# Kernel tuning notes

Measured on AMD Instinct MI355X. Metric: run time of the kernel, lower is better.

The kernel has to match this reference:

```python
"""Hybrid autoregressive decoder trunk: DEPTH layers. Each layer has a parallel-head-group token mixer and a SwiGLU channel mixer, both wrapped in sandwich RMSNorm.

The token mixer uses one combined input projection whose columns are split among three head groups:
  A) multi-head latent attention (low-rank q / kv compression, decoupled shared rotary key), causal;
  B) chunked spatial-gating MLP: u * (W_s v + b), with W_s a lower-triangular 128x128 matrix per group inside chunks of 128 positions;
  C) gated short convolution: B * causal_depthwise_conv3(C * h).
The group outputs are RMS-normalised per group, concatenated and passed through one output projection.

Inputs:
  x         (BATCH, SEQ, D_MODEL) float32
  positions (BATCH, SEQ) int32
  per-layer parameters stacked on a leading DEPTH axis
Output: (BATCH, SEQ, D_MODEL).
"""
import jax, jax.numpy as jnp
from jax import lax

D_MODEL = 1024
BATCH = 8
SEQ = 4096
DEPTH = 4

HEAD_DIM = 64
MIX_WIDTH = D_MODEL
MLA_HEADS = MIX_WIDTH // 2 // HEAD_DIM
MLA_WIDTH = MLA_HEADS * HEAD_DIM
NOPE_DIM = HEAD_DIM
ROPE_DIM = HEAD_DIM // 2
V_DIM = HEAD_DIM
Q_RANK = 3 * D_MODEL // 8
KV_RANK = 4 * HEAD_DIM
ROPE_THETA = 10000.0
Q_BLOCK = 128
SG_GROUPS = MIX_WIDTH // 4 // HEAD_DIM
SG_WIDTH = SG_GROUPS * HEAD_DIM
CHUNK = 128
CV_GROUPS = MIX_WIDTH // 4 // HEAD_DIM
CV_WIDTH = CV_GROUPS * HEAD_DIM
CONV_WIDTH = 3
D_FF = ((8 * D_MODEL + 3 * 256 - 1) // (3 * 256)) * 256
EPS = 1e-6
OFF_CQ = 0
OFF_CKV = OFF_CQ + Q_RANK
OFF_KR = OFF_CKV + KV_RANK
OFF_SG = OFF_KR + ROPE_DIM
OFF_CV = OFF_SG + 2 * SG_WIDTH
IN_WIDTH = OFF_CV + 3 * CV_WIDTH


def rms_norm(x, g):
    xf = x.astype(jnp.float32)
    y = xf * lax.rsqrt(jnp.mean(xf * xf, axis=-1, keepdims=True) + EPS)
    return y.astype(x.dtype) * g


def group_layer_norm(x, g, b, groups):
    shp = x.shape
    xf = x.astype(jnp.float32).reshape(shp[:-1] + (groups, shp[-1] // groups))
    mu = jnp.mean(xf, axis=-1, keepdims=True)
    var = jnp.mean(jnp.square(xf - mu), axis=-1, keepdims=True)
    y = ((xf - mu) * lax.rsqrt(var + EPS)).reshape(shp)
    return y.astype(x.dtype) * g + b


def rope_tables(positions):
    inv_freq = 1.0 / (ROPE_THETA ** (jnp.arange(0, ROPE_DIM // 2, dtype=jnp.float32) / (ROPE_DIM // 2)))
    ang = positions.astype(jnp.float32)[..., None] * inv_freq
    return jnp.cos(ang), jnp.sin(ang)


def apply_rope(t, cos, sin):
    tf = t.astype(jnp.float32)
    t1, t2 = jnp.split(tf, 2, axis=-1)
    return jnp.concatenate([t1 * cos - t2 * sin, t2 * cos + t1 * sin], axis=-1).astype(t.dtype)


def causal_latent_attention(q_nope, q_rope, k_nope, k_rope, v):
    b, s, h, _ = q_nope.shape
    nb = s // Q_BLOCK
    scale = (NOPE_DIM + ROPE_DIM) ** -0.5
    kpos = jnp.arange(s)

    def to_blocks(t):
        return jnp.moveaxis(t.reshape((b, nb, Q_BLOCK) + t.shape[2:]), 1, 0)

    def one_block(args):
        qn, qr, i = args
        sc = (jnp.einsum('bqhd,bkhd->bhqk', qn, k_nope)
              + jnp.einsum('bqhd,bkd->bhqk', qr, k_rope)).astype(jnp.float32) * scale
        qpos = i * Q_BLOCK + jnp.arange(Q_BLOCK)
        mask = kpos[None, :] <= qpos[:, None]
        sc = jnp.where(mask, sc, jnp.finfo(jnp.float32).min)
        p = jax.nn.softmax(sc, axis=-1).astype(v.dtype)
        return jnp.einsum('bhqk,bkhd->bqhd', p, v)

    out = lax.map(one_block, (to_blocks(q_nope), to_blocks(q_rope), jnp.arange(nb)))
    return jnp.moveaxis(out, 0, 1).reshape(b, s, h * V_DIM)


def mla_branch(z, cos, sin, q_norm_g, w_uq, kv_norm_g, w_ukv):
    b, s, _ = z.shape
    c_q = rms_norm(z[..., OFF_CQ:OFF_CKV], q_norm_g)
    q = (c_q @ w_uq).reshape(b, s, MLA_HEADS, NOPE_DIM + ROPE_DIM)
    q_nope = q[..., :NOPE_DIM]
    q_rope = apply_rope(q[..., NOPE_DIM:], cos[:, :, None, :], sin[:, :, None, :])
    c_kv = rms_norm(z[..., OFF_CKV:OFF_KR], kv_norm_g)
    kv = (c_kv @ w_ukv).reshape(b, s, MLA_HEADS, NOPE_DIM + V_DIM)
    k_nope, v = kv[..., :NOPE_DIM], kv[..., NOPE_DIM:]
    k_rope = apply_rope(z[..., OFF_KR:OFF_SG], cos, sin)
    return causal_latent_attention(q_nope, q_rope, k_nope, k_rope, v)


def sgu_branch(z, sg_ln_g, sg_ln_b, w_sp, b_sp):
    b, s, _ = z.shape
    uv = jax.nn.gelu(z[..., OFF_SG:OFF_CV])
    u, v = uv[..., :SG_WIDTH], uv[..., SG_WIDTH:]
    v = group_layer_norm(v, sg_ln_g, sg_ln_b, SG_GROUPS)
    vc = v.reshape(b, s // CHUNK, CHUNK, SG_GROUPS, HEAD_DIM)
    w_causal = w_sp * jnp.tril(jnp.ones((CHUNK, CHUNK), w_sp.dtype))
    mixed = jnp.einsum('gts,bcsge->bctge', w_causal, vc) + jnp.swapaxes(b_sp, 0, 1)[:, :, None]
    return u * mixed.reshape(b, s, SG_WIDTH)


def conv_branch(z, conv_w):
    gate_b = z[..., OFF_CV:OFF_CV + CV_WIDTH]
    gate_c = z[..., OFF_CV + CV_WIDTH:OFF_CV + 2 * CV_WIDTH]
    h = z[..., OFF_CV + 2 * CV_WIDTH:IN_WIDTH]
    y = gate_c * h
    yp = jnp.pad(y, ((0, 0), (CONV_WIDTH - 1, 0), (0, 0)))
    s = y.shape[1]
    conv = yp[:, 0:s] * conv_w[0] + yp[:, 1:s + 1] * conv_w[1] + yp[:, 2:s + 2] * conv_w[2]
    return gate_b * conv


def setup_inputs(seed: int = 0) -> dict:
    key = jax.random.key(seed)
    ks = jax.random.split(key, 24)
    L, D = DEPTH, D_MODEL

    def nrm(k, shape, fan_in):
        return jax.random.normal(k, shape, jnp.float32) * fan_in ** -0.5

    def gain(k, shape):
        return 1.0 + 0.05 * jax.random.normal(k, shape, jnp.float32)

    x = jax.random.normal(ks[0], (BATCH, SEQ, D), jnp.float32)
    offsets = jax.random.randint(ks[1], (BATCH, 1), 0, 1024, dtype=jnp.int32)
    positions = (offsets + jnp.arange(SEQ, dtype=jnp.int32)[None, :]).astype(jnp.int32)
    return {
        "x": x,
        "positions": positions,
        "mix_pre_g": gain(ks[2], (L, D)),
        "mix_post_g": gain(ks[3], (L, D)),
        "ffn_pre_g": gain(ks[4], (L, D)),
        "ffn_post_g": gain(ks[5], (L, D)),
        "w_in": nrm(ks[6], (L, D, IN_WIDTH), D),
        "q_norm_g": gain(ks[7], (L, Q_RANK)),
        "w_uq": nrm(ks[8], (L, Q_RANK, MLA_HEADS * (NOPE_DIM + ROPE_DIM)), Q_RANK),
        "kv_norm_g": gain(ks[9], (L, KV_RANK)),
        "w_ukv": nrm(ks[10], (L, KV_RANK, MLA_HEADS * (NOPE_DIM + V_DIM)), KV_RANK),
        "sg_ln_g": gain(ks[11], (L, SG_WIDTH)),
        "sg_ln_b": 0.02 * jax.random.normal(ks[12], (L, SG_WIDTH), jnp.float32),
        "w_sp": nrm(ks[13], (L, SG_GROUPS, CHUNK, CHUNK), CHUNK),
        "b_sp": gain(ks[14], (L, SG_GROUPS, CHUNK)),
        "conv_w": nrm(ks[15], (L, CONV_WIDTH, CV_WIDTH), CONV_WIDTH),
        "out_norm_g": gain(ks[16], (L, MIX_WIDTH)),
        "w_out": nrm(ks[17], (L, MIX_WIDTH, D), MIX_WIDTH),
        "w_gate": nrm(ks[18], (L, D, D_FF), D),
        "w_up": nrm(ks[19], (L, D, D_FF), D),
        "w_down": nrm(ks[20], (L, D_FF, D), D_FF),
    }


def reference(x, positions, mix_pre_g, mix_post_g, ffn_pre_g, ffn_post_g, w_in, q_norm_g, w_uq,
              kv_norm_g, w_ukv, sg_ln_g, sg_ln_b, w_sp, b_sp, conv_w, out_norm_g, w_out,
              w_gate, w_up, w_down):
    cos, sin = rope_tables(positions)
    a_end = MLA_WIDTH
    s_end = MLA_WIDTH + SG_WIDTH
    for l in range(DEPTH):
        h = rms_norm(x, mix_pre_g[l])
        z = h @ w_in[l]
        y_a = mla_branch(z, cos, sin, q_norm_g[l], w_uq[l], kv_norm_g[l], w_ukv[l])
        y_b = sgu_branch(z, sg_ln_g[l], sg_ln_b[l], w_sp[l], b_sp[l])
        y_c = conv_branch(z, conv_w[l])
        g = out_norm_g[l]
        mix = jnp.concatenate([rms_norm(y_a, g[:a_end]),
                               rms_norm(y_b, g[a_end:s_end]),
                               rms_norm(y_c, g[s_end:])], axis=-1)
        x = x + rms_norm(mix @ w_out[l], mix_post_g[l])
        h = rms_norm(x, ffn_pre_g[l])
        f = (jax.nn.silu(h @ w_gate[l]) * (h @ w_up[l])) @ w_down[l]
        x = x + rms_norm(f, ffn_post_g[l])
    return x
```

## Files before the change

### kernel.hip

```cpp
#include <hip/hip_runtime.h>
#include <hip/hip_cooperative_groups.h>
#include <cstdio>
#include <cstdint>
#include <cmath>
namespace cg = cooperative_groups;
namespace pg8 {
#define PG8_LAS __attribute__((address_space(3)))
typedef unsigned short bf16_t;
typedef short bf16x8 __attribute__((ext_vector_type(8)));
typedef float f32x4 __attribute__((ext_vector_type(4)));
typedef unsigned u32x4 __attribute__((ext_vector_type(4)));
constexpr int BM = 256, BK = 64, HALF = 128, HTB = HALF * BK * 2  , STAGE_BYTES = 8 * HTB, NXCD = 8, WGM = 8;

__host__ __device__ __forceinline__ int lds_byte(int r, int c) { const int st = (r >> 4) * 2 + (c >> 5), rr = r & 15, cc = c & 31, ob = rr * 64 + cc * 2; return st * 1024 + (ob ^ (((ob >> 9) & 1) << 5)); }
__host__ __device__ __forceinline__ void stage_rc(int b, int& R, int& C) { const int st = b / 1024, sb = b % 1024, swz = sb ^ (((sb >> 9) & 1) << 5); R = (st >> 1) * 16 + swz / 64; C = (st & 1) * 32 + (swz % 64) / 2; }
__host__ __device__ __forceinline__ int perm32(int rho) { const int n = rho >> 4, i = rho & 15; return 8 * (i >> 2) + 4 * n + (i & 3); }

struct Unit { int pm, pn; };
struct Gemm { const bf16_t* A; const bf16_t* Bt; int M, N, K; };

struct StaticOrder {
    int nM, nN, nwg, G, c;
    __host__ __device__ void init(int M, int N, int G_, int c_) { nM = M / BM; nN = N / BM; nwg = nM * nN; G = G_; c = c_; }
    __host__ __device__ bool next(int i, Unit& u) const {
// ... 335 lines not shown
    bf16_t* F; float* SS; const float* SSA;
    __device__ __forceinline__ void operator()(ACC_T, const pg8::Unit& u, int wr, int wc, int fr_, int fq_) const {
        const int fr = opq(fr_), fq = opq(fq_);
        const int rbase = u.pm * 256 + wr * 64 + fr, cl = u.pn * 256 + wc * 32 + 8 * fq;
#pragma unroll
        for (int ai = 0; ai < 2; ++ai)
#pragma unroll
            for (int m = 0; m < 4; ++m) { const int row = rbase + 128 * ai + 16 * m; float s = 0.f; float ra = 1.f;
                if (ROWSCALE) { const float* sp = SSA + (size_t)row * 16; ra = __builtin_amdgcn_rsqf((sum4(*(const f32x4*)sp) + sum4(*(const f32x4*)(sp + 4))) * (1.f / 512.f) + EPS); }
#pragma unroll
                for (int bj = 0; bj < 2; ++bj) { const f32x4 v0 = acc[ai][bj][m][0] * ra, v1 = acc[ai][bj][m][1] * ra; s += dot4(v0) + dot4(v1);
                    u32x4 w; w.x = pkbf(v0[0], v0[1]); w.y = pkbf(v0[2], v0[3]); w.z = pkbf(v1[0], v1[1]); w.w = pkbf(v1[2], v1[3]);
                    *(u32x4*)(F + (size_t)row * DM + 128 * bj + cl) = w; }
                s += __shfl_xor(s, 16); s += __shfl_xor(s, 32);
                if (fq == 0) SS[(size_t)row * 16 + 4 * u.pn + wc] = s; asm volatile("" ::: "memory"); }
    }
};

struct EpiGU {
    static constexpr bool PERM = true, AFTER_DRAIN = false;
    bf16_t* HM; const float* RS;
    __device__ __forceinline__ void operator()(ACC_T, const pg8::Unit& u, int wr, int wc, int fr_, int fq_) const {
        const int fr = opq(fr_), fq = opq(fq_);
        const int rbase = u.pm * 256 + wr * 64 + fr, cb = u.pn * 128 + wc * 32 + 8 * fq;
#pragma unroll
        for (int ai = 0; ai < 2; ++ai)
#pragma unroll
            for (int m = 0; m < 4; ++m) { const int row = rbase + 128 * ai + 16 * m; const float rx = RS[row]; float o[8];
#pragma unroll
                for (int n = 0; n < 2; ++n) { const f32x4 g = acc[ai][0][m][n] * rx, up = acc[ai][1][m][n] * rx;
#pragma unroll
                    for (int j = 0; j < 4; ++j) o[4 * n + j] = silu_f(g[j]) * up[j]; }
                u32x4 w; w.x = pkbf(o[0], o[1]); w.y = pkbf(o[2], o[3]); w.z = pkbf(o[4], o[5]); w.w = pkbf(o[6], o[7]);
                *(u32x4*)(HM + (size_t)row * DFF + cb) = w; asm volatile("" ::: "memory"); }
    }
};

__device__ __forceinline__ void conv_item(const float* src, int ldsrc, const float* gain, int k0, bf16_t* dst, int K, LAS float* scr, int lane) {
    float v[32];
    if (src) { const float* sp = src + (size_t)(k0 + (lane >> 5)) * ldsrc + (lane & 31);
#pragma unroll
        for (int i = 0; i < 32; ++i) v[i] = sp[(size_t)(2 * i) * ldsrc];
    } else {
#pragma unroll
        for (int i = 0; i < 32; ++i) v[i] = 0.f;
    }
#pragma unroll
    for (int i = 0; i < 32; ++i) scr[(2 * i + (lane >> 5)) * 33 + (lane & 31)] = v[i];
    asm volatile("s_waitcnt lgkmcnt(0)" ::: "memory");
    const int c = lane & 7;
    f32x4 g0 = (f32x4){1.f, 1.f, 1.f, 1.f}, g1 = g0;
    if (gain) { g0 = *(const f32x4*)(gain + k0 + 8 * c); g1 = *(const f32x4*)(gain + k0 + 8 * c + 4); }
#pragma unroll
    for (int j = 0; j < 4; ++j) { const int n = (lane >> 3) + 8 * j; const LAS float* t = scr + (8 * c) * 33 + n;
        u32x4 o; o.x = pkbf(t[0 * 33] * g0[0], t[1 * 33] * g0[1]); o.y = pkbf(t[2 * 33] * g0[2], t[3 * 33] * g0[3]); o.z = pkbf(t[4 * 33] * g1[0], t[5 * 33] * g1[1]); o.w = pkbf(t[6 * 33] * g1[2], t[7 * 33] * g1[3]);
        *(u32x4*)(dst + (size_t)n * K + k0 + 8 * c) = o; }
    asm volatile("s_waitcnt lgkmcnt(0)" ::: "memory");
}
__device__ __forceinline__ int zcol_of_block(int nb) {
    const int tile = nb >> 3, q = nb & 7;
    switch (tile) {
        case 0: return 32 * nb;
        case 1: return q < 4 ? 256 + 32 * q : (q == 4 ? 640 : -1);
        case 2: return 384 + 32 * q;
        case 3: return 672 + 32 * q;
        case 4: return 928 + 64 * (q & 3) + 32 * (q >> 2);
        case 5: return q < 4 ? 1440 + 32 * q : 1696 + 32 * (q - 4);
        case 6: return q < 4 ? 1568 + 32 * q : 1824 + 32 * (q - 4);
        default: return 1184 + 32 * q;
    }
}
constexpr int IT_IN = 64 * 16, IT_UQ = 24 * 6, IT_UKV = 32 * 4, IT_OUT = 32 * 16, IT_GU = 176 * 16, IT_DN = 32 * 44, IT_LAYER = IT_IN + IT_UQ + IT_UKV + IT_OUT + IT_GU + IT_DN;

__device__ __forceinline__ void p0_prologue(const Params& P, LAS unsigned char* lds) {
    const int tid = TID_OPQ(), lane = tid & 63, wid = tid >> 6;
    const int gw = blockIdx.x * NWAVES + wid, NGW = gridDim.x * NWAVES;
    LAS float* scr = (LAS float*)(lds + wid * 16384);
    bf16_t* W = (bf16_t*)(P.ws + WS_W);
    for (int it = gw; it < IT_LAYER * DEPTH; it += NGW) {
        const int l = it / IT_LAYER; int r = it - l * IT_LAYER; bf16_t* Wl = W + (size_t)l * WE_LAYER;
        if (r < IT_IN) { const int nb = r >> 4, kb = r & 15, zc = zcol_of_block(nb);
            conv_item(zc >= 0 ? P.w_in + (size_t)l * DM * INW + zc : nullptr, INW, P.mix_pre_g + l * DM, 64 * kb, Wl + WE_IN + (size_t)(32 * nb) * DM, DM, scr, lane); continue; } r -= IT_IN;
        if (r < IT_UQ) { const int nb = r / 6, kb = r - 6 * nb;
            conv_item(P.w_uq + (size_t)l * QR * 768 + 32 * nb, 768, P.q_norm_g + l * QR, 64 * kb, Wl + WE_UQ + (size_t)(32 * nb) * QR, QR, scr, lane); continue; } r -= IT_UQ;
        if (r < IT_UKV) { const int nb = r >> 2, kb = r & 3;
            conv_item(P.w_ukv + (size_t)l * KVR * 1024 + 32 * nb, 1024, P.kv_norm_g + l * KVR, 64 * kb, Wl + WE_UKV + (size_t)(32 * nb) * KVR, KVR, scr, lane); continue; } r -= IT_UKV;
        if (r < IT_OUT) { const int nb = r >> 4, kb = r & 15;
            conv_item(P.w_out + (size_t)l * DM * DM + 32 * nb, DM, P.out_norm_g + l * DM, 64 * kb, Wl + WE_OUT + (size_t)(32 * nb) * DM, DM, scr, lane); continue; } r -= IT_OUT;
        if (r < IT_GU) { const int nb = r >> 4, kb = r & 15, tile = nb >> 3, q = nb & 7;
            const float* src = (q < 4 ? P.w_gate : P.w_up) + (size_t)l * DM * DFF + 128 * tile + 32 * (q & 3);
            conv_item(src, DFF, P.ffn_pre_g + l * DM, 64 * kb, Wl + WE_GU + (size_t)(32 * nb) * DM, DM, scr, lane); continue; } r -= IT_GU;
        { const int nb = r / 44, kb = r - 44 * nb;
            conv_item(P.w_down + (size_t)l * DFF * DM + 32 * nb, DM, nullptr, 64 * kb, Wl + WE_DN + (size_t)(32 * nb) * DFF, DFF, scr, lane); }
    }
    const int gt = blockIdx.x * NTHR + tid, NGT = gridDim.x * NTHR;
    for (int i = gt; i < DEPTH * 4 * 128 * 128; i += NGT) { const int l = i >> 16, rem = i & 65535, t = (rem >> 7) & 127, s = rem & 127;
        W[(size_t)l * WE_LAYER + WE_WC + rem] = (s <= t) ? f2bf(P.w_sp[i]) : (bf16_t)0; }
    float* CS = (float*)(P.ws + WS_CS);
    for (int i = gt; i < TT * 16; i += NGT) { const int row = i >> 4, k = i & 15; const double rev = (double)P.pos[row] * P.inv_rev[k]; const float fr = (float)(rev - rint(rev));
        CS[(size_t)row * 32 + k] = __builtin_amdgcn_cosf(fr); CS[(size_t)row * 32 + 16 + k] = __builtin_amdgcn_sinf(fr); }
    bf16_t* H = (bf16_t*)(P.ws + WS_H); float* RSp = (float*)(P.ws + WS_RS);
    for (int row = 2 * gw; row < TT; row += 2 * NGW) { f32x4 v[2][4]; float ssq[2];
#pragma unroll
        for (int i = 0; i < 2; ++i) { const float* xr = P.x + (size_t)(row + i) * DM + 4 * lane;
#pragma unroll
            for (int j = 0; j < 4; ++j) v[i][j] = *(const f32x4*)(xr + 256 * j); }
#pragma unroll
        for (int i = 0; i < 2; ++i) ssq[i] = (dot4(v[i][0]) + dot4(v[i][1])) + (dot4(v[i][2]) + dot4(v[i][3]));
#pragma unroll
        for (int o = 1; o < 64; o <<= 1) { ssq[0] += __shfl_xor(ssq[0], o); ssq[1] += __shfl_xor(ssq[1], o); }
#pragma unroll
        for (int i = 0; i < 2; ++i) { if (lane == 0) RSp[row + i] = 1.f / sqrtf(ssq[i] * (1.f / DM) + EPS);
#pragma unroll
            for (int j = 0; j < 4; ++j) store4(H + (size_t)(row + i) * DM + 4 * lane + 256 * j, v[i][j]); } }
}

__device__ __forceinline__ void resid_phase(bf16_t* XB, const bf16_t* F, const float* SS, const float* gpost, float* RS, float* outf) {
    const int tid = TID_OPQ(), lane = tid & 63, wid = tid >> 6;
    const int gw = blockIdx.x * NWAVES + wid, NGW = gridDim.x * NWAVES;
    f32x4 g4[4];
#pragma unroll
    for (int j = 0; j < 4; ++j) g4[j] = *(const f32x4*)(gpost + 4 * lane + 256 * j);
    for (int row = 2 * gw; row < TT; row += 2 * NGW) {
        f32x4 v[2][4], f[2][4]; float rs[2], s2[2];
#pragma unroll
        for (int i = 0; i < 2; ++i) { const float* sp = SS + (size_t)(row + i) * 16;
            rs[i] = (sum4(*(const f32x4*)sp) + sum4(*(const f32x4*)(sp + 4))) + (sum4(*(const f32x4*)(sp + 8)) + sum4(*(const f32x4*)(sp + 12)));
#pragma unroll
            for (int j = 0; j < 4; ++j) { const size_t o = (size_t)(row + i) * DM + 4 * lane + 256 * j; v[i][j] = load4bf(XB + o); f[i][j] = load4bf(F + o); } }
#pragma unroll
        for (int i = 0; i < 2; ++i) { const float r = 1.f / sqrtf(rs[i] * (1.f / DM) + EPS); s2[i] = 0.f;
#pragma unroll
            for (int j = 0; j < 4; ++j) { v[i][j] = v[i][j] + f[i][j] * r * g4[j]; s2[i] += dot4(v[i][j]); } }
        if (outf) {
#pragma unroll
            for (int i = 0; i < 2; ++i)
#pragma unroll
                for (int j = 0; j < 4; ++j) *(f32x4*)(outf + (size_t)(row + i) * DM + 4 * lane + 256 * j) = v[i][j];
        } else {
#pragma unroll
            for (int i = 0; i < 2; ++i)
#pragma unroll
                for (int j = 0; j < 4; ++j) store4(XB + (size_t)(row + i) * DM + 4 * lane + 256 * j, v[i][j]);
#pragma unroll
            for (int o = 1; o < 64; o <<= 1) { s2[0] += __shfl_xor(s2[0], o); s2[1] += __shfl_xor(s2[1], o); }
            if (lane < 2) RS[row + lane] = 1.f / sqrtf((lane == 0 ? s2[0] : s2[1]) * (1.f / DM) + EPS);
        }
    }
}

constexpr int KSTR = 208, VSTR = 136, KBUF = 64 * KSTR, VBUF = 64 * VSTR;
constexpr int LDS_K0 = 0, LDS_V0 = 2 * KBUF;
#define MFMA32(a, b, c) __builtin_amdgcn_mfma_f32_32x32x16_bf16((a), (b), (c), 0, 0, 0)

__device__ __forceinline__ void att_qk(f32x16& p0, f32x16& p1, const LAS unsigned char* kb, const bf16x8 (&qf)[6]) {
#pragma unroll
    for (int r = 0; r < 16; ++r) { p0[r] = 0.f; p1[r] = 0.f; }
#pragma unroll
    for (int ks = 0; ks < 6; ++ks) { const bf16x8 a0 = *(const LAS bf16x8*)(kb + 32 * ks), a1 = *(const LAS bf16x8*)(kb + 32 * KSTR + 32 * ks);
        p0 = MFMA32(a0, qf[ks], p0); p1 = MFMA32(a1, qf[ks], p1); }
}
__device__ __forceinline__ void att_sm_pv(f32x16& p0, f32x16& p1, f32x16& o0, f32x16& o1, float& mrun, float& lrun, int jb, int qrel, int hi, const LAS unsigned char* vb) {
    if (jb >= 0) {
#pragma unroll
        for (int r = 0; r < 16; ++r) { const int kv = 64 * jb + crow(r, hi); if (kv > qrel) p0[r] = -1e30f; if (kv + 32 > qrel) p1[r] = -1e30f; }
    }
    float mx = fmaxf(p0[0], p1[0]);
#pragma unroll
    for (int r = 1; r < 16; ++r) mx = fmaxf(mx, fmaxf(p0[r], p1[r]));
    mx = fmaxf(mx, __shfl_xor(mx, 32));
    if (__any(mx > mrun)) {
        const float mnew = fmaxf(mrun, mx), alpha = __builtin_amdgcn_exp2f(mrun - mnew); mrun = mnew; lrun *= alpha;
#pragma unroll
        for (int r = 0; r < 16; ++r) { o0[r] *= alpha; o1[r] *= alpha; }
    }
    float ls = 0.f;
#pragma unroll
    for (int r = 0; r < 16; ++r) { p0[r] = __builtin_amdgcn_exp2f(p0[r] - mrun); p1[r] = __builtin_amdgcn_exp2f(p1[r] - mrun); ls += p0[r] + p1[r]; }
    lrun += ls;
    bf16x8 pf[4];
#pragma unroll
    for (int s = 0; s < 2; ++s) { u32x4 w0, w1;
        w0.x = pkbf(p0[8 * s], p0[8 * s + 1]); w0.y = pkbf(p0[8 * s + 2], p0[8 * s + 3]); w0.z = pkbf(p0[8 * s + 4], p0[8 * s + 5]); w0.w = pkbf(p0[8 * s + 6], p0[8 * s + 7]);
        w1.x = pkbf(p1[8 * s], p1[8 * s + 1]); w1.y = pkbf(p1[8 * s + 2], p1[8 * s + 3]); w1.z = pkbf(p1[8 * s + 4], p1[8 * s + 5]); w1.w = pkbf(p1[8 * s + 6], p1[8 * s + 7]);
        pf[s] = __builtin_bit_cast(bf16x8, w0); pf[2 + s] = __builtin_bit_cast(bf16x8, w1); }
#pragma unroll
    for (int pb = 0; pb < 2; ++pb)
#pragma unroll
        for (int s = 0; s < 2; ++s) { const int off = (32 * pb + 16 * s) * 2;
            const u32x2 a_lo = *(const LAS u32x2*)(vb + off), a_hi = *(const LAS u32x2*)(vb + off + 16);
            const u32x2 b_lo = *(const LAS u32x2*)(vb + 32 * VSTR + off), b_hi = *(const LAS u32x2*)(vb + 32 * VSTR + off + 16);
            const bf16x8 va = __builtin_bit_cast(bf16x8, (u32x4){a_lo.x, a_lo.y, a_hi.x, a_hi.y}), vbb = __builtin_bit_cast(bf16x8, (u32x4){b_lo.x, b_lo.y, b_hi.x, b_hi.y});
            o0 = MFMA32(va, pf[2 * pb + s], o0); o1 = MFMA32(vbb, pf[2 * pb + s], o1); }
}

__device__ __forceinline__ void attn_unit(LAS unsigned char* lds, int bh, int qb, const bf16_t* Qf, const bf16_t* Kf, const bf16_t* Vt, bf16_t* MIX, float* SSA) {
    const int tid = TID_OPQ(), lane = tid & 63, wid = __builtin_amdgcn_readfirstlane(tid >> 6), r32 = lane & 31, hi = lane >> 5;
    const bool grpB = wid >= 4;
    const bf16_t* Kh = Kf + (size_t)bh * SEQ * 96; const bf16_t* Vh = Vt + (size_t)bh * 64 * SEQ; const bf16_t* Qh = Qf + (size_t)bh * SEQ * 96;
    const int q0 = qb * 256, NT = 4 * qb + 4;
    bf16x8 qf[6];
    { const bf16_t* qp = Qh + (size_t)(q0 + 32 * wid + r32) * 96 + 8 * hi;
#pragma unroll
      for (int ks = 0; ks < 6; ++ks) qf[ks] = *(const bf16x8*)(qp + 16 * ks); }
    const int kr0 = tid / 12, kc0 = tid - 12 * kr0, i1 = 512 + tid, kr1 = i1 / 12, kc1 = i1 - 12 * kr1;
    const int kl0 = kr0 * KSTR + kc0 * 16, kl1 = kr1 * KSTR + kc1 * 16;
    const int vl = (tid >> 3) * VSTR + (tid & 7) * 16;
    const bf16_t* kg = Kh + (size_t)tid * 8; const bf16_t* vg = Vh + (size_t)(tid >> 3) * SEQ + (tid & 7) * 8;
    u32x4 kreg0, kreg1 = (u32x4){0u, 0u, 0u, 0u}, vreg;
#define ATT_LOAD(t) do { kreg0 = *(const u32x4*)(kg + (size_t)(t) * 64 * 96); if (tid < 256) kreg1 = *(const u32x4*)(kg + (size_t)(t) * 64 * 96 + 512 * 8); vreg = *(const u32x4*)(vg + (t) * 64); } while (0)
#define ATT_STORE(kbuf, vbuf) do { *(LAS u32x4*)(lds + LDS_K0 + (kbuf) * KBUF + kl0) = kreg0; if (tid < 256) *(LAS u32x4*)(lds + LDS_K0 + (kbuf) * KBUF + kl1) = kreg1; \
        *(LAS u32x2*)(lds + LDS_V0 + (vbuf) * VBUF + vl) = (u32x2){vreg.x, vreg.y}; *(LAS u32x2*)(lds + LDS_V0 + (vbuf) * VBUF + vl + 8) = (u32x2){vreg.z, vreg.w}; } while (0)
    f32x16 o0, o1, p0, p1;
#pragma unroll
    for (int r = 0; r < 16; ++r) { o0[r] = 0.f; o1[r] = 0.f; p0[r] = 0.f; p1[r] = 0.f; }
    float mrun = -1e30f, lrun = 0.f;
    const int qrel = 32 * wid + r32, wlim = wid >> 1;
    const LAS unsigned char* kbase = lds + LDS_K0 + r32 * KSTR + 16 * hi;
    const LAS unsigned char* vbase = lds + LDS_V0 + r32 * VSTR + 8 * hi;
    ATT_LOAD(0); ATT_STORE(0, 0); __syncthreads();
    bool have_prev = false; int vcur = 0, vprev = 0;
    for (int t = 0; t <= NT; ++t) {
        const int vnext = (vcur == 2) ? 0 : vcur + 1;
        if (t + 1 < NT) ATT_LOAD(t + 1);
        const int jb = t - (NT - 4);
        const bool need = (t < NT) && (jb <= wlim);
        if (!grpB) {
            if (need) { att_qk(p0, p1, kbase + (t & 1) * KBUF, qf); att_sm_pv(p0, p1, o0, o1, mrun, lrun, jb, qrel, hi, vbase + vcur * VBUF); }
        } else {
            if (have_prev) att_sm_pv(p0, p1, o0, o1, mrun, lrun, jb - 1, qrel, hi, vbase + vprev * VBUF);
            have_prev = need;
            if (need) att_qk(p0, p1, kbase + (t & 1) * KBUF, qf);
        }
        if (t + 1 < NT) ATT_STORE((t + 1) & 1, vnext);
        vprev = vcur; vcur = vnext;
        __syncthreads();
    }
#undef ATT_LOAD
#undef ATT_STORE
    const float ltot = lrun + __shfl_xor(lrun, 32), inv = 1.f / ltot;
    float ss = 0.f;
#pragma unroll
    for (int r = 0; r < 16; ++r) { o0[r] *= inv; o1[r] *= inv; ss += o0[r] * o0[r] + o1[r] * o1[r]; }
    ss += __shfl_xor(ss, 32);
    const int b = bh >> 3, h = bh & 7; const size_t row = (size_t)b * SEQ + q0 + 32 * wid + r32;
    if (hi == 0) SSA[row * 16 + h] = ss;
    bf16_t* op = MIX + row * DM + h * 64 + 4 * hi;
#pragma unroll
    for (int g4 = 0; g4 < 4; ++g4) { store4(op + 8 * g4, (f32x4){o0[4 * g4], o0[4 * g4 + 1], o0[4 * g4 + 2], o0[4 * g4 + 3]});
        store4(op + 32 + 8 * g4, (f32x4){o1[4 * g4], o1[4 * g4 + 1], o1[4 * g4 + 2], o1[4 * g4 + 3]}); }
}
__device__ __forceinline__ void attn_phase(LAS unsigned char* lds, const bf16_t* Qf, const bf16_t* Kf, const bf16_t* Vt, bf16_t* MIX, float* SSA) {
    const int G = gridDim.x, bx = blockIdx.x; const int vcu = (G % 8 == 0) ? (bx % 8) * (G / 8) + bx / 8 : bx;
    for (int w = vcu; w < 256; w += G) { const int bh = w >> 2, s4 = w & 3;
#pragma unroll 1
        for (int i = 0; i < 4; ++i) { const int qb = (i == 0) ? 15 - s4 : (i == 1) ? 8 + s4 : (i == 2) ? 7 - s4 : s4; attn_unit(lds, bh, qb, Qf, Kf, Vt, MIX, SSA); } }
}

__device__ __forceinline__ void sgu_unit(LAS unsigned char* lds, int chunk, const bf16_t* VNT, const bf16_t* WC, const float* bsp, const bf16_t* U, const float* SSA, bf16_t* MIX) {
    const int tid = TID_OPQ(), lane = tid & 63, wid = __builtin_amdgcn_readfirstlane(tid >> 6), r32 = lane & 31, hi = lane >> 5;
    const int g = wid >> 1, th = wid & 1;
    LAS float* red = (LAS float*)lds;
    const bf16_t* ap = VNT + ((size_t)(chunk * 4 + g) * 64 + r32) * 128 + 8 * hi;
    const bf16_t* bp = WC + ((size_t)g * 128 + 64 * th + r32) * 128 + 8 * hi;
    f32x16 acc[2][2];
#pragma unroll
    for (int a = 0; a < 2; ++a)
#pragma unroll
        for (int b = 0; b < 2; ++b)
#pragma unroll
            for (int r = 0; r < 16; ++r) acc[a][b][r] = 0.f;
#pragma unroll
    for (int ks = 0; ks < 8; ++ks) {
        const bf16x8 a0 = *(const bf16x8*)(ap + 16 * ks), a1 = *(const bf16x8*)(ap + 32 * 128 + 16 * ks);
        const bf16x8 b0 = *(const bf16x8*)(bp + 16 * ks), b1 = *(const bf16x8*)(bp + 32 * 128 + 16 * ks);
        acc[0][0] = MFMA32(a0, b0, acc[0][0]); acc[0][1] = MFMA32(a0, b1, acc[0][1]); acc[1][0] = MFMA32(a1, b0, acc[1][0]); acc[1][1] = MFMA32(a1, b1, acc[1][1]);
    }
#pragma unroll
    for (int tb = 0; tb < 2; ++tb) { const int t = 64 * th + 32 * tb + r32; const size_t row = (size_t)chunk * 128 + t; const float bias = bsp[g * 128 + t]; float ss = 0.f;
#pragma unroll
        for (int eb = 0; eb < 2; ++eb)
#pragma unroll
            for (int g4 = 0; g4 < 4; ++g4) { const f32x4 uu = load4bf(U + row * 256 + g * 64 + 32 * eb + 8 * g4 + 4 * hi);
#pragma unroll
                for (int j = 0; j < 4; ++j) { const float v = uu[j] * (acc[eb][tb][4 * g4 + j] + bias); acc[eb][tb][4 * g4 + j] = v; ss += v * v; } }
        ss += __shfl_xor(ss, 32);
        if (hi == 0) red[g * 128 + t] = ss; }
    __syncthreads();
#pragma unroll
    for (int tb = 0; tb < 2; ++tb) { const int t = 64 * th + 32 * tb + r32; const size_t row = (size_t)chunk * 128 + t;
        const float* sa = SSA + row * 16; const float rai = sqrtf((sum4(*(const f32x4*)sa) + sum4(*(const f32x4*)(sa + 4))) * (1.f / 512.f) + EPS);
        const float tot = (red[t] + red[128 + t]) + (red[256 + t] + red[384 + t]); const float rs = rai / sqrtf(tot * (1.f / 256.f) + EPS);
#pragma unroll
        for (int eb = 0; eb < 2; ++eb)
#pragma unroll
            for (int g4 = 0; g4 < 4; ++g4) store4(MIX + row * DM + 512 + g * 64 + 32 * eb + 8 * g4 + 4 * hi,
                (f32x4){acc[eb][tb][4 * g4] * rs, acc[eb][tb][4 * g4 + 1] * rs, acc[eb][tb][4 * g4 + 2] * rs, acc[eb][tb][4 * g4 + 3] * rs}); }
    __syncthreads();
}
__device__ __forceinline__ void light_phase(LAS unsigned char* lds, const bf16_t* VNT, const bf16_t* WC, const float* bsp, const bf16_t* U, const bf16_t* Y, const bf16_t* GB,
                                            const float* cw, const float* SSA, bf16_t* MIX) {
    for (int c = blockIdx.x; c < TT / 128; c += gridDim.x) sgu_unit(lds, c, VNT, WC, bsp, U, SSA, MIX);
    const int tid = TID_OPQ(), lane = tid & 63, wid = tid >> 6;
    const int gw = blockIdx.x * NWAVES + wid, NGW = gridDim.x * NWAVES;
    const f32x4 w0 = *(const f32x4*)(cw + 4 * lane), w1 = *(const f32x4*)(cw + 256 + 4 * lane), w2 = *(const f32x4*)(cw + 512 + 4 * lane);
    for (int r0 = 8 * gw; r0 < TT; r0 += 8 * NGW) { const bool first = (r0 & 4095) == 0; f32x4 y[10], gb[8], yc[8]; float ss[8];
        y[0] = first ? (f32x4){0.f, 0.f, 0.f, 0.f} : load4bf(Y + (size_t)(r0 - 2) * 256 + 4 * lane);
        y[1] = first ? (f32x4){0.f, 0.f, 0.f, 0.f} : load4bf(Y + (size_t)(r0 - 1) * 256 + 4 * lane);
#pragma unroll
        for (int i = 0; i < 8; ++i) { y[i + 2] = load4bf(Y + (size_t)(r0 + i) * 256 + 4 * lane); gb[i] = load4bf(GB + (size_t)(r0 + i) * 256 + 4 * lane); }
#pragma unroll
        for (int i = 0; i < 8; ++i) { yc[i] = gb[i] * (y[i] * w0 + y[i + 1] * w1 + y[i + 2] * w2); ss[i] = dot4(yc[i]); }
#pragma unroll
        for (int o = 1; o < 64; o <<= 1) {
#pragma unroll
            for (int i = 0; i < 8; ++i) ss[i] += __shfl_xor(ss[i], o); }
#pragma unroll
        for (int i = 0; i < 8; ++i) { const float* sa = SSA + (size_t)(r0 + i) * 16; const float rai = sqrtf((sum4(*(const f32x4*)sa) + sum4(*(const f32x4*)(sa + 4))) * (1.f / 512.f) + EPS);
            store4(MIX + (size_t)(r0 + i) * DM + 768 + 4 * lane, yc[i] * (rai / sqrtf(ss[i] * (1.f / 256.f) + EPS))); } }
}

#define XB_TMO      128
#define XB_XCNT(j)  (256  + 64 * (j))
#define XB_XSUB(j)  (1280 + 64 * (j))
#define XB_XGEN(j)  (2304 + 64 * (j))
#define XB_TOP      3328
#define XB_TOPGEN   3392
#define XCD_BAR_WORDS 3456
#define XB_SPIN_CAP (1u << 18)

__device__ __forceinline__ unsigned xb_ld(unsigned* p)              { return __hip_atomic_load(p, __ATOMIC_RELAXED, __HIP_MEMORY_SCOPE_AGENT); }
__device__ __forceinline__ unsigned xb_add(unsigned* p, unsigned v) { return __hip_atomic_fetch_add(p, v, __ATOMIC_RELAXED, __HIP_MEMORY_SCOPE_AGENT); }
__device__ __forceinline__ unsigned xb_xcc_id() { return (unsigned)__builtin_amdgcn_s_getreg((3 << 11) | 20) & 0xFu; }
#define XB_SPIN(cond, bar) do { unsigned _sp = 0; while (cond) { __builtin_amdgcn_s_sleep(1); \
    if ((++_sp & 255u) == 0u) { if (xb_ld(&(bar)[XB_TMO])) break; if (_sp > XB_SPIN_CAP) { atomicAdd(&(bar)[XB_TMO], 1u); break; } } } } while (0)

struct XcdBarrier {
    unsigned* bar; unsigned x;
    volatile LAS unsigned* st;
};

__device__ __forceinline__ XcdBarrier xcd_barrier_post(unsigned* bar, volatile LAS unsigned* st) {
    XcdBarrier b; b.bar = bar; b.x = xb_xcc_id(); b.st = st;
    if (threadIdx.x == 0) (void)xb_add(&bar[XB_XCNT(b.x)], 1u);
    return b;
}
__device__ __forceinline__ void xcd_barrier_complete(unsigned* bar, unsigned x, unsigned& nloc, unsigned& nx) {
    const unsigned G = gridDim.x * gridDim.y * gridDim.z;
    unsigned sum, cnt, mine, sp = 0u;
    for (;;) {
        sum = 0u; cnt = 0u; mine = 0u;
#pragma unroll
        for (unsigned j = 0; j < 16; ++j) { const unsigned c = xb_ld(&bar[XB_XCNT(j)]); sum += c; cnt += (c > 0u) ? 1u : 0u; mine = (j == x) ? c : mine; }
        if (sum == G) break;
        __builtin_amdgcn_s_sleep(1);
        if ((++sp & 255u) == 0u) { if (xb_ld(&bar[XB_TMO])) break; if (sp > XB_SPIN_CAP) { atomicAdd(&bar[XB_TMO], 1u); break; } }
    }
    nloc = mine > 0u ? mine : 1u; nx = cnt > 0u ? cnt : 1u;
}

__device__ __forceinline__ void xcd_barrier(const XcdBarrier& b) {
    asm volatile("s_waitcnt vmcnt(0)" ::: "memory");
    __syncthreads();
    if (threadIdx.x == 0) {
        unsigned* bar = b.bar;
        __builtin_amdgcn_s_waitcnt(0);
        unsigned nloc = b.st[0], nx = b.st[1];
        if (nloc == 0u) { xcd_barrier_complete(bar, b.x, nloc, nx); b.st[0] = nloc; b.st[1] = nx; }
        const unsigned old = xb_add(&bar[XB_XSUB(b.x)], 1u);
        const unsigned gen = old / nloc;
        if (old + 1u == (gen + 1u) * nloc) {
            __builtin_amdgcn_fence(__ATOMIC_RELEASE, "agent");
            asm volatile("s_waitcnt vmcnt(0)" ::: "memory");
            const unsigned og = xb_add(&bar[XB_TOP], 1u);
            const unsigned tg = og / nx;
            if (og + 1u == (tg + 1u) * nx) xb_add(&bar[XB_TOPGEN], 1u);
            else XB_SPIN(xb_ld(&bar[XB_TOPGEN]) == tg, bar);
            __builtin_amdgcn_fence(__ATOMIC_ACQUIRE, "agent");
            xb_add(&bar[XB_XGEN(b.x)], 1u);
            asm volatile("s_waitcnt vmcnt(0)" ::: "memory");
        } else {
            XB_SPIN(xb_ld(&bar[XB_XGEN(b.x)]) == gen, bar);
            __builtin_amdgcn_fence(__ATOMIC_ACQUIRE, "agent");
            asm volatile("s_waitcnt vmcnt(0)" ::: "memory");
        }
    }
    __syncthreads();
}
// ... 121 lines not shown
```

Measured before the change: 5.330 ms.

## Simplify attention loop: drop wave-group skew, fold max subtraction into MFMA init

Removes the staggered schedule in which half the waves delayed softmax/PV by one tile, along with the triple-buffered V ring, so all waves now run QK, softmax and PV in the same iteration over double-buffered K/V. The running max is folded into the QK MFMA accumulator init (negm), so scores come out already shifted and need no separate subtract. The max reduction uses v_max3 and the row sum uses paired adds. This lowers instruction count and register pressure, but gives up the overlap between MFMA and softmax that the skew provided across wave groups.

```diff
diff --git a/kernel.hip b/kernel.hip
--- a/kernel.hip
+++ b/kernel.hip
@@ -511,51 +511,11 @@
 constexpr int KSTR = 208, VSTR = 136, KBUF = 64 * KSTR, VBUF = 64 * VSTR;
 constexpr int LDS_K0 = 0, LDS_V0 = 2 * KBUF;
 #define MFMA32(a, b, c) __builtin_amdgcn_mfma_f32_32x32x16_bf16((a), (b), (c), 0, 0, 0)
-
-__device__ __forceinline__ void att_qk(f32x16& p0, f32x16& p1, const LAS unsigned char* kb, const bf16x8 (&qf)[6]) {
-#pragma unroll
-    for (int r = 0; r < 16; ++r) { p0[r] = 0.f; p1[r] = 0.f; }
-#pragma unroll
-    for (int ks = 0; ks < 6; ++ks) { const bf16x8 a0 = *(const LAS bf16x8*)(kb + 32 * ks), a1 = *(const LAS bf16x8*)(kb + 32 * KSTR + 32 * ks);
-        p0 = MFMA32(a0, qf[ks], p0); p1 = MFMA32(a1, qf[ks], p1); }
-}
-__device__ __forceinline__ void att_sm_pv(f32x16& p0, f32x16& p1, f32x16& o0, f32x16& o1, float& mrun, float& lrun, int jb, int qrel, int hi, const LAS unsigned char* vb) {
-    if (jb >= 0) {
-#pragma unroll
-        for (int r = 0; r < 16; ++r) { const int kv = 64 * jb + crow(r, hi); if (kv > qrel) p0[r] = -1e30f; if (kv + 32 > qrel) p1[r] = -1e30f; }
-    }
-    float mx = fmaxf(p0[0], p1[0]);
-#pragma unroll
-    for (int r = 1; r < 16; ++r) mx = fmaxf(mx, fmaxf(p0[r], p1[r]));
-    mx = fmaxf(mx, __shfl_xor(mx, 32));
-    if (__any(mx > mrun)) {
-        const float mnew = fmaxf(mrun, mx), alpha = __builtin_amdgcn_exp2f(mrun - mnew); mrun = mnew; lrun *= alpha;
-#pragma unroll
-        for (int r = 0; r < 16; ++r) { o0[r] *= alpha; o1[r] *= alpha; }
-    }
-    float ls = 0.f;
-#pragma unroll
-    for (int r = 0; r < 16; ++r) { p0[r] = __builtin_amdgcn_exp2f(p0[r] - mrun); p1[r] = __builtin_amdgcn_exp2f(p1[r] - mrun); ls += p0[r] + p1[r]; }
-    lrun += ls;
-    bf16x8 pf[4];
-#pragma unroll
-    for (int s = 0; s < 2; ++s) { u32x4 w0, w1;
-        w0.x = pkbf(p0[8 * s], p0[8 * s + 1]); w0.y = pkbf(p0[8 * s + 2], p0[8 * s + 3]); w0.z = pkbf(p0[8 * s + 4], p0[8 * s + 5]); w0.w = pkbf(p0[8 * s + 6], p0[8 * s + 7]);
-        w1.x = pkbf(p1[8 * s], p1[8 * s + 1]); w1.y = pkbf(p1[8 * s + 2], p1[8 * s + 3]); w1.z = pkbf(p1[8 * s + 4], p1[8 * s + 5]); w1.w = pkbf(p1[8 * s + 6], p1[8 * s + 7]);
-        pf[s] = __builtin_bit_cast(bf16x8, w0); pf[2 + s] = __builtin_bit_cast(bf16x8, w1); }
-#pragma unroll
-    for (int pb = 0; pb < 2; ++pb)
-#pragma unroll
-        for (int s = 0; s < 2; ++s) { const int off = (32 * pb + 16 * s) * 2;
-            const u32x2 a_lo = *(const LAS u32x2*)(vb + off), a_hi = *(const LAS u32x2*)(vb + off + 16);
-            const u32x2 b_lo = *(const LAS u32x2*)(vb + 32 * VSTR + off), b_hi = *(const LAS u32x2*)(vb + 32 * VSTR + off + 16);
-            const bf16x8 va = __builtin_bit_cast(bf16x8, (u32x4){a_lo.x, a_lo.y, a_hi.x, a_hi.y}), vbb = __builtin_bit_cast(bf16x8, (u32x4){b_lo.x, b_lo.y, b_hi.x, b_hi.y});
-            o0 = MFMA32(va, pf[2 * pb + s], o0); o1 = MFMA32(vbb, pf[2 * pb + s], o1); }
-}
+__device__ __forceinline__ float max3f(float a, float b, float c) { float r; asm("v_max3_f32 %0, %1, %2, %3" : "=v"(r) : "v"(a), "v"(b), "v"(c)); return r; }
+typedef float f32x2 __attribute__((ext_vector_type(2)));
 
 __device__ __forceinline__ void attn_unit(LAS unsigned char* lds, int bh, int qb, const bf16_t* Qf, const bf16_t* Kf, const bf16_t* Vt, bf16_t* MIX, float* SSA) {
     const int tid = TID_OPQ(), lane = tid & 63, wid = __builtin_amdgcn_readfirstlane(tid >> 6), r32 = lane & 31, hi = lane >> 5;
-    const bool grpB = wid >= 4;
     const bf16_t* Kh = Kf + (size_t)bh * SEQ * 96; const bf16_t* Vh = Vt + (size_t)bh * 64 * SEQ; const bf16_t* Qh = Qf + (size_t)bh * SEQ * 96;
     const int q0 = qb * 256, NT = 4 * qb + 4;
     bf16x8 qf[6];
@@ -568,31 +528,65 @@
     const bf16_t* kg = Kh + (size_t)tid * 8; const bf16_t* vg = Vh + (size_t)(tid >> 3) * SEQ + (tid & 7) * 8;
     u32x4 kreg0, kreg1 = (u32x4){0u, 0u, 0u, 0u}, vreg;
 #define ATT_LOAD(t) do { kreg0 = *(const u32x4*)(kg + (size_t)(t) * 64 * 96); if (tid < 256) kreg1 = *(const u32x4*)(kg + (size_t)(t) * 64 * 96 + 512 * 8); vreg = *(const u32x4*)(vg + (t) * 64); } while (0)
-#define ATT_STORE(kbuf, vbuf) do { *(LAS u32x4*)(lds + LDS_K0 + (kbuf) * KBUF + kl0) = kreg0; if (tid < 256) *(LAS u32x4*)(lds + LDS_K0 + (kbuf) * KBUF + kl1) = kreg1; \
-        *(LAS u32x2*)(lds + LDS_V0 + (vbuf) * VBUF + vl) = (u32x2){vreg.x, vreg.y}; *(LAS u32x2*)(lds + LDS_V0 + (vbuf) * VBUF + vl + 8) = (u32x2){vreg.z, vreg.w}; } while (0)
-    f32x16 o0, o1, p0, p1;
-#pragma unroll
-    for (int r = 0; r < 16; ++r) { o0[r] = 0.f; o1[r] = 0.f; p0[r] = 0.f; p1[r] = 0.f; }
-    float mrun = -1e30f, lrun = 0.f;
-    const int qrel = 32 * wid + r32, wlim = wid >> 1;
-    const LAS unsigned char* kbase = lds + LDS_K0 + r32 * KSTR + 16 * hi;
-    const LAS unsigned char* vbase = lds + LDS_V0 + r32 * VSTR + 8 * hi;
-    ATT_LOAD(0); ATT_STORE(0, 0); __syncthreads();
-    bool have_prev = false; int vcur = 0, vprev = 0;
-    for (int t = 0; t <= NT; ++t) {
-        const int vnext = (vcur == 2) ? 0 : vcur + 1;
+#define ATT_STORE(buf) do { *(LAS u32x4*)(lds + LDS_K0 + (buf) * KBUF + kl0) = kreg0; if (tid < 256) *(LAS u32x4*)(lds + LDS_K0 + (buf) * KBUF + kl1) = kreg1; \
+        *(LAS u32x2*)(lds + LDS_V0 + (buf) * VBUF + vl) = (u32x2){vreg.x, vreg.y}; *(LAS u32x2*)(lds + LDS_V0 + (buf) * VBUF + vl + 8) = (u32x2){vreg.z, vreg.w}; } while (0)
+    f32x16 o0, o1;
+#pragma unroll
+    for (int r = 0; r < 16; ++r) { o0[r] = 0.f; o1[r] = 0.f; }
+    float mrun = 0.f, lrun = 0.f;
+    f32x16 negm;
+#pragma unroll
+    for (int r = 0; r < 16; ++r) negm[r] = 0.f;
+    const int qrel = 32 * wid + r32;
+    ATT_LOAD(0); ATT_STORE(0); __syncthreads();
+    for (int t = 0; t < NT; ++t) {
+        const int buf = t & 1;
         if (t + 1 < NT) ATT_LOAD(t + 1);
         const int jb = t - (NT - 4);
-        const bool need = (t < NT) && (jb <= wlim);
-        if (!grpB) {
-            if (need) { att_qk(p0, p1, kbase + (t & 1) * KBUF, qf); att_sm_pv(p0, p1, o0, o1, mrun, lrun, jb, qrel, hi, vbase + vcur * VBUF); }
-        } else {
-            if (have_prev) att_sm_pv(p0, p1, o0, o1, mrun, lrun, jb - 1, qrel, hi, vbase + vprev * VBUF);
-            have_prev = need;
-            if (need) att_qk(p0, p1, kbase + (t & 1) * KBUF, qf);
+        if (jb <= (wid >> 1)) {
+            f32x16 p0, p1;
+            const LAS unsigned char* kb = lds + LDS_K0 + buf * KBUF + r32 * KSTR + 16 * hi;
+#pragma unroll
+            for (int ks = 0; ks < 6; ++ks) { const bf16x8 a0 = *(const LAS bf16x8*)(kb + 32 * ks), a1 = *(const LAS bf16x8*)(kb + 32 * KSTR + 32 * ks);
+                if (ks == 0) { p0 = MFMA32(a0, qf[0], negm); p1 = MFMA32(a1, qf[0], negm); }
+                else { p0 = MFMA32(a0, qf[ks], p0); p1 = MFMA32(a1, qf[ks], p1); } }
+            if (jb >= 0) {
+#pragma unroll
+                for (int r = 0; r < 16; ++r) { const int kv = 64 * jb + crow(r, hi); if (kv > qrel) p0[r] = -1e30f; if (kv + 32 > qrel) p1[r] = -1e30f; }
+            }
+            float ma = max3f(p0[0], p0[1], p1[0]), mb = max3f(p0[2], p0[3], p1[1]); ma = max3f(ma, p1[2], p1[3]);
+#pragma unroll
+            for (int r = 4; r < 16; r += 4) { ma = max3f(ma, p0[r], p0[r + 1]); mb = max3f(mb, p0[r + 2], p0[r + 3]); ma = max3f(ma, p1[r], p1[r + 1]); mb = max3f(mb, p1[r + 2], p1[r + 3]); }
+            float mx = fmaxf(ma, mb);
+            mx = fmaxf(mx, __shfl_xor(mx, 32));
+            if (t == 0 || __any(mx > 0.f)) {
+                const float dl = (t == 0) ? mx : fmaxf(mx, 0.f), alpha = __builtin_amdgcn_exp2f(-dl); mrun += dl; lrun *= alpha;
+#pragma unroll
+                for (int r = 0; r < 16; ++r) { p0[r] -= dl; p1[r] -= dl; o0[r] *= alpha; o1[r] *= alpha; negm[r] = -mrun; }
+            }
+            f32x2 ls2 = (f32x2){0.f, 0.f};
+#pragma unroll
+            for (int r = 0; r < 16; ++r) { p0[r] = __builtin_amdgcn_exp2f(p0[r]); p1[r] = __builtin_amdgcn_exp2f(p1[r]); }
+#pragma unroll
+            for (int r = 0; r < 16; r += 2) { ls2 += (f32x2){p0[r], p0[r + 1]}; ls2 += (f32x2){p1[r], p1[r + 1]}; }
+            lrun += ls2.x + ls2.y;
+            bf16x8 pf[4];
+#pragma unroll
+            for (int s = 0; s < 2; ++s) { u32x4 w0, w1;
+                w0.x = pkbf(p0[8 * s], p0[8 * s + 1]); w0.y = pkbf(p0[8 * s + 2], p0[8 * s + 3]); w0.z = pkbf(p0[8 * s + 4], p0[8 * s + 5]); w0.w = pkbf(p0[8 * s + 6], p0[8 * s + 7]);
+                w1.x = pkbf(p1[8 * s], p1[8 * s + 1]); w1.y = pkbf(p1[8 * s + 2], p1[8 * s + 3]); w1.z = pkbf(p1[8 * s + 4], p1[8 * s + 5]); w1.w = pkbf(p1[8 * s + 6], p1[8 * s + 7]);
+                pf[s] = __builtin_bit_cast(bf16x8, w0); pf[2 + s] = __builtin_bit_cast(bf16x8, w1); }
+            const LAS unsigned char* vb = lds + LDS_V0 + buf * VBUF + r32 * VSTR + 8 * hi;
+#pragma unroll
+            for (int pb = 0; pb < 2; ++pb)
+#pragma unroll
+                for (int s = 0; s < 2; ++s) { const int off = (32 * pb + 16 * s) * 2;
+                    const u32x2 a_lo = *(const LAS u32x2*)(vb + off), a_hi = *(const LAS u32x2*)(vb + off + 16);
+                    const u32x2 b_lo = *(const LAS u32x2*)(vb + 32 * VSTR + off), b_hi = *(const LAS u32x2*)(vb + 32 * VSTR + off + 16);
+                    const bf16x8 va = __builtin_bit_cast(bf16x8, (u32x4){a_lo.x, a_lo.y, a_hi.x, a_hi.y}), vbb = __builtin_bit_cast(bf16x8, (u32x4){b_lo.x, b_lo.y, b_hi.x, b_hi.y});
+                    o0 = MFMA32(va, pf[2 * pb + s], o0); o1 = MFMA32(vbb, pf[2 * pb + s], o1); }
         }
-        if (t + 1 < NT) ATT_STORE((t + 1) & 1, vnext);
-        vprev = vcur; vcur = vnext;
+        if (t + 1 < NT) ATT_STORE(buf ^ 1);
         __syncthreads();
     }
 #undef ATT_LOAD
```

After: 5.121 ms. -3.9%, faster.
